# Kernel tuning notes

Hardware: AMD Instinct MI355X
Metric: run time of the kernel (lower is better)

## Reference

```python
"""One inference step (prompt group + sample group, shared weights) of a hybrid decoder layer.

Layer (sandwich-normed, parallel-branch Griffin-style merge):
  h = RMSNorm_pre(x); P = h @ w_in  (single combined input projection, columns split into
      [S5 input u (SSM_WIDTH) | conv h (CONV_WIDTH) | conv gate B | conv gate C | gate_A (D) | gate_B (D)])
  branch A: S5 diagonal complex SSM over groups of 16 channels (64-dim complex state per group,
      ZOH discretisation, associative scan), y = Re(C s) + D u, GELU, GLU to D_MODEL
  branch B: short gated conv  y = W_conv_out( B * conv3( C * h ) )  (causal depthwise width 3)
  m = sigmoid(gate_A) * yA + sigmoid(gate_B) * yB ; x = x + RMSNorm_post(m @ w_o)
  x = x + RMSNorm_post_ffn( SwiGLU( RMSNorm_pre_ffn(x) ) )
16 learned meta tokens are prepended to prompt sequences and dropped from y_prompt.

Inputs:  x_prompt (BATCH, SEQ, D_MODEL), x_sample (DEC_BATCH, DEC_SEQ, D_MODEL),
  state_ssm_re / state_ssm_im (DEPTH, DEC_BATCH, SSM_GROUPS, SSM_STATE),
  state_conv (DEPTH, DEC_BATCH, CONV_K-1, CONV_WIDTH), then weights (leading DEPTH axis).
Output tuple:
  y_prompt (BATCH, SEQ, D_MODEL), y_sample (DEC_BATCH, DEC_SEQ, D_MODEL),
  prompt_ssm_re, prompt_ssm_im (DEPTH, BATCH, SSM_GROUPS, SSM_STATE), prompt_conv (DEPTH, BATCH, CONV_K-1, CONV_WIDTH),
  sample_ssm_re, sample_ssm_im (DEPTH, DEC_BATCH, SSM_GROUPS, SSM_STATE), sample_conv (DEPTH, DEC_BATCH, CONV_K-1, CONV_WIDTH)
"""
import math
import jax, jax.numpy as jnp
from jax import lax

D_MODEL = 4096
BATCH = 4
SEQ = 2048
DEPTH = 1
DEC_BATCH = 128
DEC_SEQ = 8

N_META = 16
SSM_WIDTH = D_MODEL // 2
SSM_GROUP = 16
SSM_GROUPS = SSM_WIDTH // SSM_GROUP
SSM_STATE = 64
CONV_WIDTH = D_MODEL // 2
CONV_K = 3
D_FF = ((8 * D_MODEL + 3 * 256 - 1) // (3 * 256)) * 256
IN_COLS = SSM_WIDTH + 3 * CONV_WIDTH + 2 * D_MODEL
DT_MIN = 0.001
DT_MAX = 0.1
EPS = 1e-6


def rmsnorm(x, g):
    x32 = x.astype(jnp.float32)
    y = x32 * lax.rsqrt(jnp.mean(x32 * x32, axis=-1, keepdims=True) + EPS)
    return (y * g.astype(jnp.float32)).astype(x.dtype)


def _scan_op(left, right):
    a1, b1 = left
    a2, b2 = right
    return a1 * a2, a2 * b1 + b2


def s5_mixer(u, s0_re, s0_im, lam_re, lam_im, log_dt, b_re, b_im, c_re, c_im, d_skip):
    f32 = jnp.float32
    n, l, _ = u.shape
    u32 = u.astype(f32).reshape(n, l, SSM_GROUPS, SSM_GROUP)
    lam = lax.complex(lam_re.astype(f32), lam_im.astype(f32))
    dt = jnp.exp(log_dt.astype(f32))[:, None]
    lam_bar = jnp.exp(lam * dt)
    b_bar = ((lam_bar - 1.0) / lam)[:, :, None] * lax.complex(b_re.astype(f32), b_im.astype(f32))
    bu = jnp.einsum('nlgh,gph->nlgp', u32.astype(jnp.complex64), b_bar)
    s0 = lax.complex(s0_re.astype(f32), s0_im.astype(f32))
    bu = bu.at[:, 0].add(lam_bar * s0)
    a = jnp.broadcast_to(lam_bar, bu.shape)
    _, s = lax.associative_scan(_scan_op, (a, bu), axis=1)
    c = lax.complex(c_re.astype(f32), c_im.astype(f32))
    y = jnp.real(jnp.einsum('nlgp,ghp->nlgh', s, c)) + d_skip.astype(f32).reshape(SSM_GROUPS, SSM_GROUP) * u32
    s_last = s[:, -1]
    return y.reshape(n, l, SSM_WIDTH), jnp.real(s_last), jnp.imag(s_last)


def short_conv_mixer(h, gate_b, gate_c, conv_state, conv_w):
    l = h.shape[1]
    z = gate_c * h
    zp = jnp.concatenate([conv_state.astype(z.dtype), z], axis=1)
    y = conv_w[0] * zp[:, 0:l]
    for k in range(1, CONV_K):
        y = y + conv_w[k] * zp[:, k:k + l]
    return gate_b * y, zp[:, -(CONV_K - 1):]


def trunk_layer(x, s_re, s_im, conv_state, g_pre_mix, w_in, lam_re, lam_im, log_dt, b_re, b_im,
                c_re, c_im, ssm_d, w_glu_v, w_glu_g, conv_w, w_conv_out, w_o, g_post_mix,
                g_pre_ffn, w_ffn_gate, w_ffn_up, w_ffn_down, g_post_ffn):
    hn = rmsnorm(x, g_pre_mix)
    proj = hn @ w_in
    o1 = SSM_WIDTH
    o2 = o1 + CONV_WIDTH
    o3 = o2 + CONV_WIDTH
    o4 = o3 + CONV_WIDTH
    o5 = o4 + D_MODEL
    u = proj[..., :o1]
    ch = proj[..., o1:o2]
    cb = proj[..., o2:o3]
    cc = proj[..., o3:o4]
    ga = proj[..., o4:o5]
    gb = proj[..., o5:]
    y_ssm, ns_re, ns_im = s5_mixer(u, s_re, s_im, lam_re, lam_im, log_dt, b_re, b_im, c_re, c_im, ssm_d)
    y_ssm = jax.nn.gelu(y_ssm).astype(x.dtype)
    y_a = (y_ssm @ w_glu_v) * jax.nn.sigmoid(y_ssm @ w_glu_g)
    y_conv, n_conv = short_conv_mixer(ch, cb, cc, conv_state, conv_w)
    y_b = y_conv @ w_conv_out
    merged = jax.nn.sigmoid(ga) * y_a + jax.nn.sigmoid(gb) * y_b
    x = x + rmsnorm(merged @ w_o, g_post_mix)
    hf = rmsnorm(x, g_pre_ffn)
    f = (jax.nn.silu(hf @ w_ffn_gate) * (hf @ w_ffn_up)) @ w_ffn_down
    x = x + rmsnorm(f, g_post_ffn)
    return x, ns_re, ns_im, n_conv


def setup_inputs(seed: int = 0) -> dict:
    key = jax.random.key(seed)
    ks = jax.random.split(key, 32)
    f32 = jnp.float32

    def nrm(k, shape, scale):
        return jax.random.normal(k, shape, f32) * scale

    def gain(k, shape):
        return 1.0 + 0.02 * jax.random.normal(k, shape, f32)

    n_idx = jnp.arange(SSM_STATE, dtype=f32)
    lam_im = jnp.broadcast_to(math.pi * n_idx, (DEPTH, SSM_GROUPS, SSM_STATE)) + nrm(ks[8], (DEPTH, SSM_GROUPS, SSM_STATE), 0.01)
    return {
        'x_prompt': nrm(ks[0], (BATCH, SEQ, D_MODEL), 1.0),
        'x_sample': nrm(ks[1], (DEC_BATCH, DEC_SEQ, D_MODEL), 1.0),
        'state_ssm_re': nrm(ks[2], (DEPTH, DEC_BATCH, SSM_GROUPS, SSM_STATE), 0.1),
        'state_ssm_im': nrm(ks[3], (DEPTH, DEC_BATCH, SSM_GROUPS, SSM_STATE), 0.1),
        'state_conv': nrm(ks[4], (DEPTH, DEC_BATCH, CONV_K - 1, CONV_WIDTH), 1.0),
        'meta_tokens': nrm(ks[5], (N_META, D_MODEL), 1.0),
        'g_pre_mix': gain(ks[6], (DEPTH, D_MODEL)),
        'w_in': nrm(ks[7], (DEPTH, D_MODEL, IN_COLS), D_MODEL ** -0.5),
        'ssm_lambda_re': -0.5 + nrm(ks[9], (DEPTH, SSM_GROUPS, SSM_STATE), 0.01),
        'ssm_lambda_im': lam_im,
        'ssm_log_dt': jax.random.uniform(ks[10], (DEPTH, SSM_GROUPS), f32, math.log(DT_MIN), math.log(DT_MAX)),
        'ssm_b_re': nrm(ks[11], (DEPTH, SSM_GROUPS, SSM_STATE, SSM_GROUP), (2 * SSM_GROUP) ** -0.5),
        'ssm_b_im': nrm(ks[12], (DEPTH, SSM_GROUPS, SSM_STATE, SSM_GROUP), (2 * SSM_GROUP) ** -0.5),
        'ssm_c_re': nrm(ks[13], (DEPTH, SSM_GROUPS, SSM_GROUP, SSM_STATE), (2 * SSM_STATE) ** -0.5),
        'ssm_c_im': nrm(ks[14], (DEPTH, SSM_GROUPS, SSM_GROUP, SSM_STATE), (2 * SSM_STATE) ** -0.5),
        'ssm_d': nrm(ks[15], (DEPTH, SSM_WIDTH), 1.0),
        'w_glu_v': nrm(ks[16], (DEPTH, SSM_WIDTH, D_MODEL), SSM_WIDTH ** -0.5),
        'w_glu_g': nrm(ks[17], (DEPTH, SSM_WIDTH, D_MODEL), SSM_WIDTH ** -0.5),
        'conv_w': nrm(ks[18], (DEPTH, CONV_K, CONV_WIDTH), CONV_K ** -0.5),
        'w_conv_out': nrm(ks[19], (DEPTH, CONV_WIDTH, D_MODEL), CONV_WIDTH ** -0.5),
        'w_o': nrm(ks[20], (DEPTH, D_MODEL, D_MODEL), D_MODEL ** -0.5),
        'g_post_mix': gain(ks[21], (DEPTH, D_MODEL)),
        'g_pre_ffn': gain(ks[22], (DEPTH, D_MODEL)),
        'w_ffn_gate': nrm(ks[23], (DEPTH, D_MODEL, D_FF), D_MODEL ** -0.5),
        'w_ffn_up': nrm(ks[24], (DEPTH, D_MODEL, D_FF), D_MODEL ** -0.5),
        'w_ffn_down': nrm(ks[25], (DEPTH, D_FF, D_MODEL), D_FF ** -0.5),
        'g_post_ffn': gain(ks[26], (DEPTH, D_MODEL)),
    }


def reference(x_prompt, x_sample, state_ssm_re, state_ssm_im, state_conv, meta_tokens, g_pre_mix, w_in,
              ssm_lambda_re, ssm_lambda_im, ssm_log_dt, ssm_b_re, ssm_b_im, ssm_c_re, ssm_c_im, ssm_d,
              w_glu_v, w_glu_g, conv_w, w_conv_out, w_o, g_post_mix, g_pre_ffn, w_ffn_gate, w_ffn_up,
              w_ffn_down, g_post_ffn):
    nb = x_prompt.shape[0]
    meta = jnp.broadcast_to(meta_tokens.astype(x_prompt.dtype)[None], (nb, N_META, D_MODEL))
    xp = jnp.concatenate([meta, x_prompt], axis=1)
    xs = x_sample
    zero_s = jnp.zeros((nb, SSM_GROUPS, SSM_STATE), jnp.float32)
    zero_c = jnp.zeros((nb, CONV_K - 1, CONV_WIDTH), xp.dtype)
    p_re, p_im, p_cv, s_re, s_im, s_cv = [], [], [], [], [], []
    for i in range(DEPTH):
        lw = (g_pre_mix[i], w_in[i], ssm_lambda_re[i], ssm_lambda_im[i], ssm_log_dt[i], ssm_b_re[i],
              ssm_b_im[i], ssm_c_re[i], ssm_c_im[i], ssm_d[i], w_glu_v[i], w_glu_g[i], conv_w[i],
              w_conv_out[i], w_o[i], g_post_mix[i], g_pre_ffn[i], w_ffn_gate[i], w_ffn_up[i],
              w_ffn_down[i], g_post_ffn[i])
        xp, a_re, a_im, a_cv = trunk_layer(xp, zero_s, zero_s, zero_c, *lw)
        xs, b_re, b_im, b_cv = trunk_layer(xs, state_ssm_re[i], state_ssm_im[i], state_conv[i], *lw)
        p_re.append(a_re)
        p_im.append(a_im)
        p_cv.append(a_cv)
        s_re.append(b_re)
        s_im.append(b_im)
        s_cv.append(b_cv)
    y_prompt = xp[:, N_META:]
    return (y_prompt, xs, jnp.stack(p_re), jnp.stack(p_im), jnp.stack(p_cv),
            jnp.stack(s_re), jnp.stack(s_im), jnp.stack(s_cv))
```

## Files before the change

### kernel.hip

```cpp
#include <hip/hip_runtime.h>
#include <cstdio>
#include <cstdint>
#define MK_N_LAUNCHES 1
namespace pg8 {
#define PG8_LAS __attribute__((address_space(3)))
typedef unsigned short bf16_t;
typedef short bf16x8 __attribute__((ext_vector_type(8)));
typedef float f32x4 __attribute__((ext_vector_type(4)));
typedef unsigned u32x4 __attribute__((ext_vector_type(4)));
constexpr int BM = 256, BK = 64, HALF = 128, HTB = HALF * BK * 2  , STAGE_BYTES = 8 * HTB, NXCD = 8, WGM = 8;

__host__ __device__ __forceinline__ int lds_byte(int r, int c) { const int st = (r >> 4) * 2 + (c >> 5), rr = r & 15, cc = c & 31, ob = rr * 64 + cc * 2; return st * 1024 + (ob ^ (((ob >> 9) & 1) << 5)); }
__host__ __device__ __forceinline__ void stage_rc(int b, int& R, int& C) { const int st = b / 1024, sb = b % 1024, swz = sb ^ (((sb >> 9) & 1) << 5); R = (st >> 1) * 16 + swz / 64; C = (st & 1) * 32 + (swz % 64) / 2; }
__host__ __device__ __forceinline__ int perm32(int rho) { const int n = rho >> 4, i = rho & 15; return 8 * (i >> 2) + 4 * n + (i & 3); }

struct Unit { int pm, pn, kt0, nkt, part; };
struct Gemm { const bf16_t* A; const bf16_t* Bt; int M, N, K; };

__device__ __forceinline__ long long pack_unit(int pm, int pn, int part, int kt0, int nkt) { return (long long)(unsigned)(pm | (pn << 8) | (part << 16) | (kt0 << 20)) | ((long long)nkt << 32); }
__device__ __forceinline__ Unit unpack_unit(long long d) { const unsigned lo = (unsigned)d; Unit u; u.pm = lo & 255; u.pn = (lo >> 8) & 255; u.part = (lo >> 16) & 15; u.kt0 = lo >> 20; u.nkt = (int)(d >> 32); return u; }
template <int M_, int N_, int K_> struct StaticOrderT {
    static constexpr int nM = M_ / BM, nN = N_ / BM, nwg = nM * nN, nktf = K_ / BK, WG = (nM % 6 == 0) ? 6 : WGM;
    int G, c;
    __device__ __forceinline__ void init(int G_, int c_) { G = G_; c = c_; }
    __device__ __forceinline__ long long next(int i) const { const int L = i * G + c; return L >= nwg ? -1ll : map(L); }
    __device__ __forceinline__ int max_units() const { return (nwg + G - 1) / G; }
    __device__ __forceinline__ static long long map(int L) {
        int wgid = L; { constexpr int q = nwg / NXCD, r = nwg % NXCD; const int xcd = wgid % NXCD, off = wgid / NXCD; wgid = (xcd < r ? xcd * (q + 1) : r * (q + 1) + (xcd - r) * q) + off; }
        constexpr int nig = WG * nN; const int gid = wgid / nig, fm = gid * WG, gsz = (nM - fm) < WG ? (nM - fm) : WG;
        return pack_unit(fm + ((wgid % nig) % gsz), (wgid % nig) / gsz, 0, 0, nktf);
    }
};
template <int MW_, int M_, int N_, int K_, int SPLIT> struct TailSplitOrderT {
    typedef StaticOrderT<MW_, N_, K_> WO;
    static constexpr int nMw = MW_ / BM, nN = N_ / BM, nTail = (M_ - MW_) / BM * nN, np = K_ / BK / 2, base = np / SPLIT, rem = np % SPLIT;
    WO W; int nwhole;
    __device__ __forceinline__ void init(int G_, int c_) { W.init(G_, c_); nwhole = c_ < WO::nwg ? (WO::nwg - c_ + G_ - 1) / G_ : 0; }
    __device__ __forceinline__ long long next(int i) const {
        if (i < nwhole) return W.next(i);
        if (i != nwhole || W.c >= nTail * SPLIT) return -1ll;
        const int part = W.c % SPLIT, tu = W.c / SPLIT;
        return pack_unit(nMw + tu / nN, tu % nN, part, 2 * (part * base + (part < rem ? part : rem)), 2 * (base + (part < rem ? 1 : 0)));
    }
    __device__ __forceinline__ int max_units() const { return W.max_units() + 1; }
};
template <int M_, int N_, int K_, int SPLIT, int GRID> struct RoundsTailOrderT {
    typedef StaticOrderT<M_, N_, K_> WO;
    static constexpr int R = WO::nwg / GRID, nTail = WO::nwg % GRID, nkp = K_ / BK / SPLIT;
    static_assert(nTail * SPLIT <= GRID && nkp % 2 == 0 && nkp >= 2 && nkp * SPLIT * BK == K_, "RoundsTailOrderT geometry");
    int c;
    __device__ __forceinline__ void init(int c_) { c = c_; }
    __device__ __forceinline__ long long next(int i) const {
        if (i < R) return WO::map(i * GRID + c);
        if (i != R || c >= nTail * SPLIT) return -1ll;
        const Unit u = unpack_unit(WO::map(R * GRID + c / SPLIT)); const int part = c % SPLIT;
        return pack_unit(u.pm, u.pn, 1 + part, part * nkp, nkp);
    }
    __device__ __forceinline__ int max_units() const { return R + (nTail ? 1 : 0); }
};
__device__ __forceinline__ unsigned cvt_pk_bf16(float lo, float hi) { unsigned r; asm volatile("v_cvt_pk_bf16_f32 %0, %1, %2" : "=v"(r) : "v"(lo), "v"(hi)); return r; }
typedef float f32x2 __attribute__((ext_vector_type(2)));
struct NoHook { __device__ __forceinline__ void operator()() const {} };
typedef int i32x4 __attribute__((ext_vector_type(4)));
template <bool I8> __device__ __forceinline__ f32x4 mma1(bf16x8 b, bf16x8 a, f32x4 c) {
    if constexpr (I8) return __builtin_bit_cast(f32x4, __builtin_amdgcn_mfma_i32_16x16x64_i8(__builtin_bit_cast(i32x4, b), __builtin_bit_cast(i32x4, a), __builtin_bit_cast(i32x4, c), 0, 0, 0));
    else return __builtin_amdgcn_mfma_f32_16x16x32_bf16(b, a, c, 0, 0, 0);
}
template <class Epi, class Sched, bool ALIGN_EPI = false, bool SP2 = false, class Hook = NoHook, bool I8 = false>
__device__ __forceinline__ void gemm_phase(PG8_LAS unsigned char* lds, const Gemm g, const Sched& S, const Epi& E, const Hook& hook = Hook()) {
    const int tid = threadIdx.x, wid = __builtin_amdgcn_readfirstlane(tid >> 6), lane = tid & 63, wr = wid >> 2, wc = wid & 3, fr = lane & 15, fq = lane >> 4;
    const int K = g.K;
    unsigned voffA[2], voffB[2];
#pragma unroll
    for (int i = 0; i < 2; ++i) { int R, C; stage_rc(tid * 16 + i * 8192, R, C); const int Rb = Epi::PERM ? ((R & ~31) + perm32(R & 31)) : R;
        voffA[i] = (unsigned)(R * K + C) * 2u; voffB[i] = (unsigned)(Rb * K + C) * 2u; }
    const size_t kstep = (size_t)(BK * 2);
    const size_t hstep = (size_t)HALF * K * 2;
    const size_t tstep = 2 * hstep;
    const unsigned ldsw = (unsigned)wid * 1024u;
    const int aoff = lds_byte(wr * 64 + fr, fq * 8), boff = lds_byte(wc * 32 + fr, fq * 8);
#define PG8_SA(b, h) (((b) * 2 + (h)) * HTB)
#define PG8_SB(b, h) ((4 + (b) * 2 + (h)) * HTB)
// ... 264 lines not shown
#pragma unroll
        for (int bj = 0; bj < 2; ++bj) { sb[bj][0] = *(const f32x4*)(SB + cq + bj * HALF); sb[bj][1] = *(const f32x4*)(SB + cq + bj * HALF + 4); }
#pragma unroll
        for (int ai = 0; ai < 2; ++ai)
#pragma unroll
            for (int m = 0; m < 4; ++m) { const float sa = SA[row0 + ai * HALF + m * 16];
#pragma unroll
                for (int bj = 0; bj < 2; ++bj)
                    ob.st8(v0 + (unsigned)((ai * HALF + m * 16) * 4096 + bj * HALF), pack8u(sigm4(acc[ai][bj][m][0] * (sb[bj][0] * sa)), sigm4(acc[ai][bj][m][1] * (sb[bj][1] * sa)))); }
    }
};
struct EpiSwiGluI8 {
    static constexpr bool PERM = true, AFTER_DRAIN = false;
    bf16_t* H; f32x4* XS; const float* SA; const float* SB;
    __device__ __forceinline__ void operator()(const f32x4 (&acc)[2][2][4][2], const Unit& u, int wr, int wc, int fr, int fq) const {
        if (u.part != 0) {
            const OutBuf ob(XS, (size_t)192 * 16 * 512 * 16); const unsigned v0 = ((unsigned)blockIdx.x * 16u * 512u + threadIdx.x) * 16u;
#pragma unroll
            for (int ai = 0; ai < 2; ++ai)
#pragma unroll
                for (int bj = 0; bj < 2; ++bj)
#pragma unroll
                    for (int m = 0; m < 4; ++m) ob.st(v0, (unsigned)(((ai * 2 + bj) * 4 + m) * 8192), pack8(acc[ai][bj][m][0], acc[ai][bj][m][1]));
            return;
        }
        const int row0 = u.pm * BM + wr * 64 + fr, col = u.pn * 128 + wc * 32 + 8 * fq, cq = u.pn * BM + wc * 32 + 8 * fq;
        const f32x4 sg0 = *(const f32x4*)(SB + cq), sg1 = *(const f32x4*)(SB + cq + 4), su0 = *(const f32x4*)(SB + cq + HALF), su1 = *(const f32x4*)(SB + cq + HALF + 4);
        const OutBuf ob(H, (size_t)9216 * 11008 * 2); const unsigned v0 = (unsigned)(row0 * 11008 + col) * 2u;
#pragma unroll
        for (int ai = 0; ai < 2; ++ai)
#pragma unroll
            for (int m = 0; m < 4; ++m) { const float sa = SA[row0 + ai * HALF + m * 16];
                const f32x4 g0 = acc[ai][0][m][0] * (sg0 * sa), g1 = acc[ai][0][m][1] * (sg1 * sa);
                ob.st(v0, (unsigned)((ai * HALF + m * 16) * 11008) * 2u, pack8(g0 * sigm4(g0) * (acc[ai][1][m][0] * (su0 * sa)), g1 * sigm4(g1) * (acc[ai][1][m][1] * (su1 * sa)))); }
    }
};
}
constexpr int NWAVES = 8;
constexpr int DM = 4096, NBATCH = 4, SEQ = 2048, NMETA = 16, DBATCH = 128, DSEQ = 8;
constexpr int MP = NBATCH * SEQ, MSMP = DBATCH * DSEQ, M = MP + MSMP;
constexpr int SSMW = 2048, NG = 128, GS = 16, NST = 64, CONVW = 2048, DFF = 11008, INCOLS = 16384;
constexpr int NMETACOLS = 6144;
constexpr float EPS = 1e-6f;
#ifndef MK_N_LAUNCHES
#define MK_N_LAUNCHES 1
#endif
constexpr int N_PHASES = 12;
#ifndef MK_NCONV
#define MK_NCONV 0
#endif
#ifndef MK_P7_TAIL
#define MK_P7_TAIL 1
#endif
#ifndef MK_DN_CONV
#define MK_DN_CONV 11008
#endif
#ifndef MK_DN_P2
#define MK_DN_P2 11008
#endif
constexpr int DN_CONV = MK_DN_CONV, DN_P2 = MK_DN_P2;
constexpr int NCONV = MK_NCONV;
constexpr int N_LAUNCHES = MK_N_LAUNCHES;

constexpr size_t OUT_Y = 0, OUT_PRE = (size_t)M * DM, OUT_PIM = OUT_PRE + NBATCH * NG * NST, OUT_PCV = OUT_PIM + NBATCH * NG * NST,
                 OUT_SRE = OUT_PCV + NBATCH * 2 * CONVW, OUT_SIM = OUT_SRE + (size_t)DBATCH * NG * NST, OUT_SCV = OUT_SIM + (size_t)DBATCH * NG * NST,
                 OUT_END = OUT_SCV + (size_t)DBATCH * 2 * CONVW;

constexpr size_t MiB = 1u << 20;
constexpr size_t WS_CTL = 0, CTL_ZERO_BYTES = 64 * 1024;
constexpr size_t WS_LB = 1 * MiB;
constexpr size_t WS_BB = WS_LB + 256 * 1024;
constexpr size_t WS_PM = WS_BB + 1 * MiB;
constexpr size_t WS_HNM = WS_PM + 384 * 1024;
constexpr size_t WS_SMETA = WS_HNM + 128 * 1024;
constexpr size_t WS_SS1 = 3 * MiB;
constexpr size_t WS_SS2 = WS_SS1 + (size_t)M * 64 * 4;
constexpr size_t WS_WIN = 8 * MiB;
constexpr size_t WS_WGLU = WS_WIN + (size_t)INCOLS * DM * 2;
constexpr size_t WS_WCO = WS_WGLU + (size_t)2 * DM * SSMW * 2;
constexpr size_t WS_WO = WS_WCO + (size_t)DM * CONVW * 2;
constexpr size_t WS_WUP = WS_WO + (size_t)DM * DM * 2;
constexpr size_t WS_WDN = WS_WUP + (size_t)2 * DFF * DM * 2;
constexpr size_t WS_ACT = WS_WDN + (size_t)DM * DFF * 2;
constexpr size_t A36 = (size_t)M * 2048 * 2, A72 = 2 * A36;
constexpr size_t WS_R0 = WS_ACT;
constexpr size_t WS_R1 = WS_R0 + A72;
constexpr size_t WS_R2 = WS_R1 + A72;
constexpr size_t WS_R3 = WS_R2 + A36;
constexpr size_t WS_R4 = WS_R3 + A72;
constexpr size_t WS_R5 = WS_R4 + A72;
constexpr size_t WS_R6 = WS_R5 + A72;
constexpr size_t WS_END = WS_R6 + 2 * A72;
constexpr size_t WS_FR = WS_R6;
constexpr int NFRAG = 84;
constexpr size_t WS_H = WS_R1;
static_assert(WS_SS2 + (size_t)M * 64 * 4 <= WS_WIN && WS_SMETA + 64 * 1024 <= WS_SS1, "small region");
static_assert(WS_H + (size_t)M * DFF * 2 <= WS_R5, "H overlay");
static_assert(WS_END <= 1024 * MiB, "workspace budget");
constexpr int CW_BAR = 1024;
static_assert((CW_BAR + 5504) * 4 <= (int)CTL_ZERO_BYTES, "barrier words inside the memset region");

constexpr int RING_OFF = 0, RING_BYTES = 131072;
constexpr int SSM_WB = 32 * 528;
constexpr int TOT_OFF = 8 * SSM_WB;
constexpr int MISC_OFF = 147456 - 256;
static_assert(TOT_OFF + 8192 <= MISC_OFF && RING_BYTES <= MISC_OFF, "LDS map");
constexpr int LDS_BYTES = 147456;

#define GAS __attribute__((address_space(1)))
#define LAS __attribute__((address_space(3)))
typedef unsigned short bf16;
typedef unsigned v4u __attribute__((ext_vector_type(4)));
typedef unsigned v2u __attribute__((ext_vector_type(2)));
// ... 72 lines not shown
            XB_SPIN(xb_ld(&bar[XB_XGEN(b.x)]) == gen, bar);
            __builtin_amdgcn_fence(__ATOMIC_ACQUIRE, "agent");
            asm volatile("s_waitcnt vmcnt(0)" ::: "memory");
        }
    }
    __syncthreads();
}
__device__ __forceinline__ void xcd_local_sync(const XcdBarrier& b) {
    asm volatile("" ::: "memory"); __builtin_amdgcn_s_barrier(); asm volatile("" ::: "memory");
    if (threadIdx.x == 0) {
        unsigned* bar = b.bar; unsigned nloc = b.st[0], nx = b.st[1];
        if (nloc == 0u) { xcd_barrier_complete(bar, b.x, nloc, nx); b.st[0] = nloc; b.st[1] = nx; }
        const unsigned old = xb_add(&bar[XB_LSUB(b.x)], 1u), gen = old / nloc;
        if (old + 1u == (gen + 1u) * nloc) xb_add(&bar[XB_LGEN(b.x)], 1u);
        else XB_SPIN(xb_ld(&bar[XB_LGEN(b.x)]) == gen, bar);
    }
    asm volatile("" ::: "memory"); __builtin_amdgcn_s_barrier(); asm volatile("" ::: "memory");
}
struct XcdSyncHook { XcdBarrier b; __device__ __forceinline__ void operator()() const { xcd_local_sync(b); } };
__device__ __forceinline__ float wave_sum(float v) {
#pragma unroll
    for (int o = 1; o < 64; o <<= 1) v += __shfl_xor(v, o);
    return v;
}
__device__ __forceinline__ float gelu_tanh(float x) {
    const float y = 0.7978845608028654f * (x + 0.044715f * x * x * x);
    const float e = __builtin_amdgcn_exp2f(2.885390081777927f * y);
    const float th = 1.0f - 2.0f * __builtin_amdgcn_rcpf(e + 1.0f);
    return 0.5f * x * (1.0f + th);
}
#ifndef MK_NT_COPY
#define MK_NT_COPY 1
#endif
#ifndef MK_WDROP
#define MK_WDROP 0
#endif
__device__ __forceinline__ unsigned f2bfw(float f) { unsigned u = __builtin_bit_cast(unsigned, f); const int sh = 16 + MK_WDROP; return ((u + ((1u << (sh - 1)) - 1u) + ((u >> sh) & 1u)) >> sh) << MK_WDROP; }
__device__ __forceinline__ unsigned pk2w(float lo, float hi) { return MK_WDROP ? (f2bfw(lo) | (f2bfw(hi) << 16)) : pk2(lo, hi); }
template <bool NT = false> __device__ __forceinline__ void p0_transpose_item(const float* W, int Nsrc, int c0, bf16* WT, int K, int r0, int k0, LAS unsigned* scr, int lane) {
    const float* src = W + (size_t)k0 * Nsrc + c0 + lane;
    float v[64];
#pragma unroll
    for (int i = 0; i < 64; ++i) v[i] = __builtin_nontemporal_load(src + (size_t)i * Nsrc);
#pragma unroll
    for (int i = 0; i < 32; ++i) scr[i * 66 + lane] = pk2w(v[2 * i], v[2 * i + 1]);
    LDS_WAIT(); asm volatile("" ::: "memory");
    const int c = lane & 7;
#pragma unroll
    for (int j = 0; j < 8; ++j) { const int n = (lane >> 3) + 8 * j; const LAS unsigned* s = scr + (4 * c) * 66 + n;
        v4u o; o.x = s[0]; o.y = s[66]; o.z = s[132]; o.w = s[198];
        GAS v4u* d = (GAS v4u*)(WT + (size_t)(r0 + n) * K + k0 + 8 * c); if (NT) __builtin_nontemporal_store(o, d); else *d = o; }
    LDS_WAIT(); asm volatile("" ::: "memory");
}
__device__ __forceinline__ unsigned q8pack(f32x4 v) {
    unsigned w = 0u;
    w = __builtin_amdgcn_cvt_pk_u8_f32(__builtin_rintf(v.x + 128.0f), 0, w); w = __builtin_amdgcn_cvt_pk_u8_f32(__builtin_rintf(v.y + 128.0f), 1, w);
    w = __builtin_amdgcn_cvt_pk_u8_f32(__builtin_rintf(v.z + 128.0f), 2, w); w = __builtin_amdgcn_cvt_pk_u8_f32(__builtin_rintf(v.w + 128.0f), 3, w);
    return w ^ 0x80808080u;
}
__device__ __forceinline__ void rms_row_to_bf16(const float* xrow, const float* g, bf16* orow, signed char* q8row, float* q8scale, int lane) {
    const GAS f32x4* xr = (const GAS f32x4*)xrow + lane; const GAS f32x4* gr = (const GAS f32x4*)g + lane;
    f32x4 v[16]; float s = 0.f;
#pragma unroll
    for (int j = 0; j < 16; ++j) { v[j] = xr[64 * j]; s += (v[j].x * v[j].x + v[j].y * v[j].y) + (v[j].z * v[j].z + v[j].w * v[j].w); }
    const float rstd = 1.0f / sqrtf(wave_sum(s) * (1.0f / DM) + EPS);
    GAS v2u* o8 = (GAS v2u*)orow + lane; float amax = 0.f;
#pragma unroll
    for (int j = 0; j < 16; ++j) { const f32x4 gv = gr[64 * j]; v[j] = v[j] * rstd * gv; v2u o; o.x = pk2(v[j].x, v[j].y); o.y = pk2(v[j].z, v[j].w); o8[64 * j] = o;
        amax = fmaxf(amax, fmaxf(fmaxf(fabsf(v[j].x), fabsf(v[j].y)), fmaxf(fabsf(v[j].z), fabsf(v[j].w)))); }
    if (q8row) {
#pragma unroll
        for (int o = 1; o < 64; o <<= 1) amax = fmaxf(amax, __shfl_xor(amax, o));
        const float qs = amax > 0.f ? 127.0f / amax : 0.f;
        if (lane == 0) *q8scale = amax * (1.0f / 127.0f);
        GAS unsigned* q4 = (GAS unsigned*)q8row + lane;
#pragma unroll
        for (int j = 0; j < 16; ++j) q4[64 * j] = q8pack(v[j] * qs);
    }
}

__device__ __forceinline__ void q8_strip(const float* W, int Nsrc, int c0, signed char* WT8, float* SB, int r0, LAS unsigned char* lds, int wave, int lane) {
    LAS float* red = (LAS float*)(lds + 12288); LAS unsigned* scr = (LAS unsigned*)(lds + wave * 16384);
    const float* src = W + (size_t)(wave * 512) * Nsrc + c0 + lane;
    float amax = 0.f;
    for (int t = 0; t < 8; ++t) { float v[64];
#pragma unroll
        for (int i = 0; i < 64; ++i) v[i] = src[(size_t)(t * 64 + i) * Nsrc];
#pragma unroll
        for (int i = 0; i < 64; ++i) amax = fmaxf(amax, fabsf(v[i])); }
    red[wave * 64 + lane] = amax;
    __syncthreads();
    float cmax = 0.f;
#pragma unroll
    for (int w = 0; w < 8; ++w) cmax = fmaxf(cmax, red[w * 64 + lane]);
    const float qs = cmax > 0.f ? 127.0f / cmax : 0.f;
    if (wave == 0) SB[r0 + lane] = cmax * (1.0f / 127.0f);
    for (int t = 0; t < 8; ++t) { float v[64];
#pragma unroll
        for (int i = 0; i < 64; ++i) v[i] = src[(size_t)(t * 64 + i) * Nsrc];
#pragma unroll
        for (int i = 0; i < 16; ++i) scr[i * 66 + lane] = q8pack((f32x4){v[4 * i] * qs, v[4 * i + 1] * qs, v[4 * i + 2] * qs, v[4 * i + 3] * qs});
        LDS_WAIT(); asm volatile("" ::: "memory");
        const int c = lane & 3;
#pragma unroll
        for (int jj = 0; jj < 4; ++jj) { const int n = (lane >> 2) + 16 * jj; const LAS unsigned* sq = scr + (4 * c) * 66 + n;
            v4u o; o.x = sq[0]; o.y = sq[66]; o.z = sq[132]; o.w = sq[198];
// ... 226 lines not shown
#pragma unroll
                    for (int i = 0; i < 8; ++i) { const int hp = kb + i; float x = 0.f; if (t >= ks) { x = MT[((t - ks) << 8) + (h << 4) + hp]; if (t == ks && h == hp) x += DD[h]; } v[i] = x; }
                } else { const int fg = f - 52, rb = fg >> 3, ks = fg & 7, t = 2 * rb + (row >> 4), h = row & 15;
#pragma unroll
                    for (int i = 0; i < 8; ++i) { const int q = 16 * ks + kb + i, p = q & 63; const float cr = CR[h * 64 + p], ci = CI[h * 64 + p], lr = LPR[(t + 1) * 64 + p], li = LPI[(t + 1) * 64 + p];
                        v[i] = (q < 64) ? (cr * lr - ci * li) : -(cr * li + ci * lr); }
                }
                v4u o; o.x = pk2(v[0], v[1]); o.y = pk2(v[2], v[3]); o.z = pk2(v[4], v[5]); o.w = pk2(v[6], v[7]);
                *(GAS v4u*)(FRg + (size_t)pr * 16) = o;
            }
            __syncthreads();
        }
        LAS unsigned* scr = (LAS unsigned*)(lds + RING_OFF + wave * 16384);
        if (bx >= G - NG) { const int st = bx - (G - NG);
            q8_strip(w_in, INCOLS, 8192 + 64 * st, WT_IN8, SBIN, 64 * st, lds + RING_OFF, wave, lane); }
        constexpr int I_IN = (DM / 64) * (8192 / 64);
        for (int it = gw; it < I_IN; it += NGW) {
            const int nblk = 8192 / 64, kb = it / nblk, nb = it % nblk, r0 = nb * 64; int c0;
            if (r0 < 2048) c0 = r0;
            else if (r0 < 6144) { const int q = r0 - 2048; c0 = (((q >> 7) & 1) ? 6144 : 2048) + 128 * (q >> 8) + (q & 127); }
            else if (r0 < 8192) c0 = 4096 + (r0 - 6144);
            else c0 = r0;
            p0_transpose_item(w_in, INCOLS, c0, WT_IN, DM, r0, kb * 64, scr, lane);
        }
        for (int it = gw; it < 2 * (DFF / 256) * (DM / 64); it += NGW) {
            const int kc = it / (2 * (DFF / 256)), sp = it % (2 * (DFF / 256)), sel = sp / (DFF / 256), c0 = (sp % (DFF / 256)) * 256 + 4 * lane;
            const GAS f32x4* src = (const GAS f32x4*)((sel ? w_ffn_up : w_ffn_gate) + (size_t)(kc * 64) * DFF + c0);
            f32x4 mx = (f32x4){0.f, 0.f, 0.f, 0.f};
#pragma unroll
            for (int t = 0; t < 4; ++t) { f32x4 v[16];
#pragma unroll
                for (int i = 0; i < 16; ++i) v[i] = __builtin_nontemporal_load(src + (size_t)(t * 16 + i) * (DFF / 4));
#pragma unroll
                for (int i = 0; i < 16; ++i) { mx.x = fmaxf(mx.x, fabsf(v[i].x)); mx.y = fmaxf(mx.y, fabsf(v[i].y)); mx.z = fmaxf(mx.z, fabsf(v[i].z)); mx.w = fmaxf(mx.w, fabsf(v[i].w)); } }
            *(GAS f32x4*)(AMX + (size_t)kc * (2 * DFF) + 256 * (c0 >> 7) + 128 * sel + (c0 & 127)) = mx; }
        for (int m = gw; m < M + NMETA; m += NGW) {
            const float* xr = m < MP ? x_prompt + (size_t)m * DM : (m < M ? x_sample + (size_t)(m - MP) * DM : meta + (size_t)(m - M) * DM);
            bf16* orow = m < M ? HN + (size_t)m * DM : HNM + (size_t)(m - M) * DM;
            rms_row_to_bf16(xr, g_pre_mix, orow, m < M ? HN8 + (size_t)m * DM : nullptr, SAH + (m < M ? m : 0), lane);
        }
        if (BOTH(0)) GRID_BAR();
    }

    if (IN(1)) {
      const int GG = G - NCONV;
      if (NCONV == 0 || bx >= GG) {
        const int cw0 = NCONV ? (bx - GG) * NWAVES + wave : gw, cwn = NCONV ? NCONV * NWAVES : NGW;
        const float* w_glu_v = in_ptr(16); const float* w_glu_g = in_ptr(17); const float* w_conv_out = in_ptr(19); const float* w_o = in_ptr(20);
        const float* w_ffn_gate = in_ptr(23); const float* w_ffn_up = in_ptr(24); const float* w_ffn_down = in_ptr(25);
#ifdef MK_PROBE_C2
        for (int rep = 0; rep < 2; ++rep) {
#endif
        constexpr int I_UP = (2 * DFF / 64) * (DM / 256), I_GLU = (SSMW / 256) * (2 * DM / 64), I_CO = (CONVW / 256) * (DM / 64), I_O = (DM / 256) * (DM / 64);
        constexpr int NITEMS = I_UP + I_GLU + I_CO + I_O + DN_CONV;
        for (int it = cw0; it < NITEMS; it += cwn) {
            int r = it;
            if (r < I_UP) { const int ch = r / (2 * DFF / 64), st = r % (2 * DFF / 64), r0 = st * 64; float cmax = 0.f;
#pragma unroll
                for (int c = 0; c < DM / 64; ++c) cmax = fmaxf(cmax, AMX[c * (2 * DFF) + r0 + lane]);
                if (ch == 0) SB[r0 + lane] = cmax * (1.0f / 127.0f);
                q8_run<4>(((r0 >> 7) & 1) ? w_ffn_up : w_ffn_gate, DFF, 128 * (r0 >> 8) + (r0 & 127), WT_UP8, r0, ch * 256, cmax > 0.f ? 127.0f / cmax : 0.f, lane); continue; } r -= I_UP;
            if (r < I_GLU) { const int nblk = 2 * DM / 64, kb = r / nblk, nb = r % nblk, r0 = nb * 64; const int c0 = 128 * (r0 >> 8) + (r0 & 127);
                { LAS unsigned* scr = (LAS unsigned*)(lds + RING_OFF + wave * 16384); for (int t = 0; t < 4; ++t) p0_transpose_item<MK_NT_COPY != 0>(((r0 >> 7) & 1) ? w_glu_g : w_glu_v, DM, c0, WT_GLU, SSMW, r0, kb * 256 + 64 * t, scr, lane); } continue; } r -= I_GLU;
            if (r < I_CO) { const int nblk = DM / 64, kb = r / nblk, nb = r % nblk; { LAS unsigned* scr = (LAS unsigned*)(lds + RING_OFF + wave * 16384); for (int t = 0; t < 4; ++t) p0_transpose_item<MK_NT_COPY != 0>(w_conv_out, DM, nb * 64, WT_CO, CONVW, nb * 64, kb * 256 + 64 * t, scr, lane); } continue; } r -= I_CO;
            if (r < I_O) { const int nblk = DM / 64, kb = r / nblk, nb = r % nblk; { LAS unsigned* scr = (LAS unsigned*)(lds + RING_OFF + wave * 16384); for (int t = 0; t < 4; ++t) p0_transpose_item<MK_NT_COPY != 0>(w_o, DM, nb * 64, WT_O, DM, nb * 64, kb * 256 + 64 * t, scr, lane); } continue; } r -= I_O;
            { LAS unsigned* scr = (LAS unsigned*)(lds + RING_OFF + wave * 16384); const int nblk = DM / 64, kb = r / nblk, nb = r % nblk; p0_transpose_item<MK_NT_COPY != 0>(w_ffn_down, DM, nb * 64, WT_DN, DFF, nb * 64, kb * 64, scr, lane); }
        }
#ifdef MK_PROBE_C2
        }
#endif
      }
      if (NCONV == 0) __syncthreads();
      if (NCONV == 0 || bx < GG) {
        LAS float* red = (LAS float*)(lds + RING_OFF);
        for (int t = bx; t < NMETACOLS / 16; t += GG) {
            const int n0 = t * 16, kbase = wave * 512;
            const bf16* ap = HNM + (size_t)(lane & 15) * DM + kbase + 8 * (lane >> 4);
            const bf16* bp = WT_IN + (size_t)(n0 + (lane & 15)) * DM + kbase + 8 * (lane >> 4);
            f32x4 acc = (f32x4){0.f, 0.f, 0.f, 0.f};
#pragma unroll 4
            for (int k = 0; k < 512; k += 32) { const bf16x8 af = *(const GAS bf16x8*)(ap + k), bf = *(const GAS bf16x8*)(bp + k);
                acc = __builtin_amdgcn_mfma_f32_16x16x32_bf16(af, bf, acc, 0, 0, 0); }
#pragma unroll
            for (int r = 0; r < 4; ++r) red[(wave * 4 + r) * 64 + lane] = acc[r];
            __syncthreads();
            LAS float* pmt = red + 2048;
            if (tid < 256) { const int r = tid >> 6; float s = 0.f;
#pragma unroll
                for (int w = 0; w < 8; ++w) s += red[(w * 4 + r) * 64 + lane];
                PM[(size_t)(4 * (lane >> 4) + r) * NMETACOLS + n0 + (lane & 15)] = s; pmt[(4 * (lane >> 4) + r) * 16 + (lane & 15)] = s; }
            __syncthreads();
            if (t < NG && wave == 0) {
                const int gp = t * 64 + lane; const float lbr = LB[gp], lbi = LB[8192 + gp]; float bbr[16], bbi[16], sr = 0.f, si = 0.f;
#pragma unroll
                for (int h = 0; h < 16; ++h) { bbr[h] = BB[gp * 16 + h]; bbi[h] = BB[131072 + gp * 16 + h]; }
                for (int tau = 0; tau < NMETA; ++tau) { float br = 0.f, bi = 0.f;
#pragma unroll
                    for (int h = 0; h < 16; ++h) { const float uu = pmt[tau * 16 + h]; br = fmaf(bbr[h], uu, br); bi = fmaf(bbi[h], uu, bi); }
                    const float nr = lbr * sr - lbi * si + br, ni = lbr * si + lbi * sr + bi; sr = nr; si = ni; }
                SMETA[gp] = sr; SMETA[8192 + gp] = si;
            }
        }
        __syncthreads();
#ifdef MK_PROBE_G2
        for (int rep = 0; rep < 2; ++rep) {
#endif
        { pg8::Gemm g{(const bf16*)HN8, (const bf16*)WT_IN8, M, 8192, DM / 2}; typedef pg8::StaticOrderT<M, 8192, DM / 2> SO; SO S; S.init(GG, bx);
          pg8::EpiGateI8 E{SGA, SGB, SAH, SBIN};
          pg8::gemm_phase<pg8::EpiGateI8, SO, true, true, pg8::NoHook, true>(lds + RING_OFF, g, S, E); }
        { pg8::Gemm g{HN, WT_IN, M, 8192, DM}; typedef pg8::StaticOrderT<M, 8192, DM> SO; SO S; S.init(GG, NCONV ? bx : (bx + G / 2) % G);
          pg8::EpiProj E{U, Z, CB, SGA, SGB};
          pg8::gemm_phase<pg8::EpiProj, SO, true, true>(lds + RING_OFF, g, S, E); }
#ifdef MK_PROBE_G2
        }
#endif
      }
        if (BOTH(1)) GRID_BAR();
    }

// ... 4 lines not shown
            for (int it = bx; it < NBATCH * NG; it += G) {
                const int g = __builtin_amdgcn_readfirstlane(G == 256 ? 64 * ((bx >> 2) & 1) + 32 * (it >> 8) + (bx >> 3) : it >> 2), b = __builtin_amdgcn_readfirstlane(it & 3);
                ssm_tile<true>(wb, (LAS float*)(lds + TOT_OFF + par * 4096), U, YS, ws + WS_FR + (size_t)g * NFRAG * 1024, LB, SMETA, st_re, st_im, out, g, b, b * SEQ + 256 * wave, wave, lane);
                par ^= 1; }
            for (int it = bx; it < NG / 2; it += G) {
                const int g = __builtin_amdgcn_readfirstlane(2 * it + (wave >> 2)), tile = wave & 3;
                ssm_tile<false>(wb, (LAS float*)(lds + TOT_OFF), U, YS, ws + WS_FR + (size_t)g * NFRAG * 1024, LB, SMETA, st_re, st_im, out, g, 32 * tile, MP + 256 * tile, wave, lane); }
            if (bx >= NG / 2) {
                const float* st_cv = in_ptr(4); const float* conv_w = in_ptr(18);
            const int nthr = (G - NG / 2) * NWAVES * 64, t0 = ((bx - NG / 2) * NWAVES + wave) * 64 + lane;
            for (int it = t0; it < M * (CONVW / 8); it += nthr) {
                const int row = it >> 8, c = (it & 255) * 8;
                float z1[8], z2[8];
                const v4u z0w = *(const GAS v4u*)(Z + (size_t)row * CONVW + c), cbw = *(const GAS v4u*)(CB + (size_t)row * CONVW + c);
                int t; const float* sv1 = nullptr; const float* sv2 = nullptr; int m1 = -1, m2 = -1;
                if (row < MP) { t = row & (SEQ - 1); if (t < 1) m1 = 15; if (t < 2) m2 = 14 + t; }
                else { const int sI = row - MP, b = sI >> 3; t = sI & 7; if (t < 1) sv1 = st_cv + (size_t)(b * 2 + 1) * CONVW + c; if (t < 2) sv2 = st_cv + (size_t)(b * 2 + t) * CONVW + c; }
                if (t >= 1) { const v4u w = *(const GAS v4u*)(Z + (size_t)(row - 1) * CONVW + c); z1[0] = bflo(w.x); z1[1] = bfhi(w.x); z1[2] = bflo(w.y); z1[3] = bfhi(w.y); z1[4] = bflo(w.z); z1[5] = bfhi(w.z); z1[6] = bflo(w.w); z1[7] = bfhi(w.w); }
                else if (sv1) {
#pragma unroll
                    for (int e = 0; e < 8; ++e) z1[e] = sv1[e]; }
                else {
#pragma unroll
                    for (int e = 0; e < 8; ++e) { const int cc = c + e, q = 2048 + (cc >> 7) * 256 + (cc & 127); z1[e] = PM[(size_t)m1 * NMETACOLS + q] * PM[(size_t)m1 * NMETACOLS + q + 128]; } }
                if (t >= 2) { const v4u w = *(const GAS v4u*)(Z + (size_t)(row - 2) * CONVW + c); z2[0] = bflo(w.x); z2[1] = bfhi(w.x); z2[2] = bflo(w.y); z2[3] = bfhi(w.y); z2[4] = bflo(w.z); z2[5] = bfhi(w.z); z2[6] = bflo(w.w); z2[7] = bfhi(w.w); }
                else if (sv2) {
#pragma unroll
                    for (int e = 0; e < 8; ++e) z2[e] = sv2[e]; }
                else {
#pragma unroll
                    for (int e = 0; e < 8; ++e) { const int cc = c + e, q = 2048 + (cc >> 7) * 256 + (cc & 127); z2[e] = PM[(size_t)m2 * NMETACOLS + q] * PM[(size_t)m2 * NMETACOLS + q + 128]; } }
                const float z0[8] = {bflo(z0w.x), bfhi(z0w.x), bflo(z0w.y), bfhi(z0w.y), bflo(z0w.z), bfhi(z0w.z), bflo(z0w.w), bfhi(z0w.w)};
                const float cbv[8] = {bflo(cbw.x), bfhi(cbw.x), bflo(cbw.y), bfhi(cbw.y), bflo(cbw.z), bfhi(cbw.z), bflo(cbw.w), bfhi(cbw.w)};
                float y[8];
#pragma unroll
                for (int e = 0; e < 8; ++e) y[e] = cbv[e] * (conv_w[c + e] * z2[e] + conv_w[CONVW + c + e] * z1[e] + conv_w[2 * CONVW + c + e] * z0[e]);
                v4u o; o.x = pk2(y[0], y[1]); o.y = pk2(y[2], y[3]); o.z = pk2(y[4], y[5]); o.w = pk2(y[6], y[7]);
                *(GAS v4u*)(YC + (size_t)row * CONVW + c) = o;
            }
            for (int it = t0; it < (NBATCH + DBATCH) * 2 * CONVW; it += nthr) {
                const int c = it & (CONVW - 1), k = (it >> 11) & 1, sq = it >> 12;
                if (sq < NBATCH) out[OUT_PCV + (size_t)(sq * 2 + k) * CONVW + c] = bf1(Z[(size_t)(sq * SEQ + SEQ - 2 + k) * CONVW + c]);
                else { const int b = sq - NBATCH; out[OUT_SCV + (size_t)(b * 2 + k) * CONVW + c] = bf1(Z[(size_t)(MP + b * DSEQ + DSEQ - 2 + k) * CONVW + c]); }
            }
            }
        }
        if (BOTH(2)) GRID_BAR();
    }

    if (IN(3)) {
        pg8::Gemm g{YS, WT_GLU, M, 2 * DM, SSMW}; typedef pg8::StaticOrderT<M, 2 * DM, SSMW> SO; SO S; S.init(G, bx);
        pg8::EpiGlu E{SGA, M1};
        pg8::gemm_phase<pg8::EpiGlu, SO, true, true>(lds + RING_OFF, g, S, E);
        if (bx >= G / 2) {
            if (DN_P2 < (DFF / 64) * (DM / 64)) { const float* w_ffn_down = in_ptr(25); LAS unsigned* scr = (LAS unsigned*)(lds + RING_OFF + wave * 16384); constexpr int I_DN = (DFF / 64) * (DM / 64);
              for (int it = DN_P2 + ((bx - G / 2) * NWAVES + wave); it < I_DN; it += (G - G / 2) * NWAVES) { const int nblk = DM / 64, kb = it / nblk, nb = it % nblk;
                  p0_transpose_item<MK_NT_COPY != 0>(w_ffn_down, DM, nb * 64, WT_DN, DFF, nb * 64, kb * 64, scr, lane); } }
        }
        if (BOTH(3)) GRID_BAR();
    }
    if (IN(4)) {
        pg8::Gemm g{YC, WT_CO, M, DM, CONVW}; typedef pg8::TailSplitOrderT<MP, M, DM, CONVW, 4> SO; SO S; S.init(G, bx);
        pg8::EpiConvOut E{SGB, M1, MG, XT, MP, MSMP};
        pg8::gemm_phase<pg8::EpiConvOut, SO, true, true>(lds + RING_OFF, g, S, E);
        if (BOTH(4)) GRID_BAR();
    }
    if (IN(5)) {
        for (int it = gw; it < 2 * MSMP; it += NGW) {
            const int r = it >> 1, cbase = (it & 1) * 2048; const size_t ro = (size_t)(MP + r) * DM + cbase;
            const GAS v4u* xp = (const GAS v4u*)(XT + (size_t)r * DM + cbase) + lane;
            const GAS v4u* m1 = (const GAS v4u*)(M1 + ro) + lane; const GAS v2u* sg = (const GAS v2u*)((const GAS unsigned char*)SGB + ro) + lane; GAS v4u* mg = (GAS v4u*)(MG + ro) + lane;
#pragma unroll
            for (int j = 0; j < 4; ++j) { f32x4 a0, a1; pg8::unpack8(xp[64 * j], a0, a1);
#pragma unroll
                for (int p = 1; p < 4; ++p) { f32x4 c0, c1; pg8::unpack8(xp[64 * j + (size_t)p * MSMP * DM / 8], c0, c1); a0 = a0 + c0; a1 = a1 + c1; }
                f32x4 b0, b1, s0, s1; pg8::unpack8(m1[64 * j], b0, b1); { const v2u w = sg[64 * j]; pg8::u32x2 w2; w2.x = w.x; w2.y = w.y; pg8::unpack8u(w2, s0, s1); }
                mg[64 * j] = pg8::pack8(b0 + s0 * a0, b1 + s1 * a1); }
        }
        if (BOTH(5)) GRID_BAR();
    }
    if (IN(6)) {
        pg8::Gemm g{MG, WT_O, M, DM, DM}; typedef pg8::TailSplitOrderT<MP, M, DM, DM, 4> SO; SO S; S.init(G, bx);
        pg8::EpiBf16Parts E{OB, XT, MP, MSMP};
        pg8::gemm_phase<pg8::EpiBf16Parts, SO, true, true>(lds + RING_OFF, g, S, E);
        if (BOTH(6)) GRID_BAR();
    }
    if (IN(7)) {
        const float* x_prompt = in_ptr(0); const float* x_sample = in_ptr(1); const float* g_post_mix = in_ptr(21); const float* g_pre_ffn = in_ptr(22);
        for (int m = gw; m < M; m += NGW) {
            const GAS f32x4* xr = (const GAS f32x4*)(m < MP ? x_prompt + (size_t)m * DM : x_sample + (size_t)(m - MP) * DM) + 2 * lane;
            const GAS f32x4* g1 = (const GAS f32x4*)g_post_mix + 2 * lane; const GAS f32x4* g2 = (const GAS f32x4*)g_pre_ffn + 2 * lane;
            GAS v4u* ob = (GAS v4u*)(OB + (size_t)m * DM) + lane;
            f32x4 v[8][2]; float s = 0.f;
            if (m < MP) {
#pragma unroll
                for (int j = 0; j < 8; ++j) pg8::unpack8(ob[64 * j], v[j][0], v[j][1]);
            } else {
                const GAS v4u* xp = (const GAS v4u*)(XT + (size_t)(m - MP) * DM) + lane;
#pragma unroll
                for (int j = 0; j < 8; ++j) { f32x4 a0, a1; pg8::unpack8(xp[64 * j], a0, a1);
#pragma unroll
                    for (int p = 1; p < 4; ++p) { f32x4 c0, c1; pg8::unpack8(xp[64 * j + (size_t)p * MSMP * DM / 8], c0, c1); a0 = a0 + c0; a1 = a1 + c1; }
                    pg8::unpack8(pg8::pack8(a0, a1), v[j][0], v[j][1]); }
            }
#pragma unroll
            for (int j = 0; j < 8; ++j)
#pragma unroll
                for (int q = 0; q < 2; ++q) s += (v[j][q].x * v[j][q].x + v[j][q].y * v[j][q].y) + (v[j][q].z * v[j][q].z + v[j][q].w * v[j][q].w);
            const float rstd = 1.0f / sqrtf(wave_sum(s) * (1.0f / DM) + EPS);
            s = 0.f;
#pragma unroll
// ... 133 lines not shown
```

Measured before the change: 3.410 ms.

## Replace per-64 weight transpose with vectorized double-buffered LDS transpose routine

Weight fp32-to-bf16 transposes for the GLU, conv-out, output and FFN-down matrices now go through a new routine. Each lane loads float4 vectors instead of scalars and the next 64-row slab is prefetched while the current one is written out through LDS. The FFN-down items are regrouped into 128-row chunks, and the dead code that deferred part of the down transpose into phase 3 is removed. The static tile order also drops the special 6-row grouping case and always uses WGM. The aim is fewer, wider global loads and better latency hiding in the weight-prep phase, at the cost of higher register pressure from the two 16-entry float4 buffers.

```diff
diff --git a/kernel.hip b/kernel.hip
--- a/kernel.hip
+++ b/kernel.hip
@@ -20,14 +20,14 @@
 __device__ __forceinline__ long long pack_unit(int pm, int pn, int part, int kt0, int nkt) { return (long long)(unsigned)(pm | (pn << 8) | (part << 16) | (kt0 << 20)) | ((long long)nkt << 32); }
 __device__ __forceinline__ Unit unpack_unit(long long d) { const unsigned lo = (unsigned)d; Unit u; u.pm = lo & 255; u.pn = (lo >> 8) & 255; u.part = (lo >> 16) & 15; u.kt0 = lo >> 20; u.nkt = (int)(d >> 32); return u; }
 template <int M_, int N_, int K_> struct StaticOrderT {
-    static constexpr int nM = M_ / BM, nN = N_ / BM, nwg = nM * nN, nktf = K_ / BK, WG = (nM % 6 == 0) ? 6 : WGM;
+    static constexpr int nM = M_ / BM, nN = N_ / BM, nwg = nM * nN, nktf = K_ / BK;
     int G, c;
     __device__ __forceinline__ void init(int G_, int c_) { G = G_; c = c_; }
     __device__ __forceinline__ long long next(int i) const { const int L = i * G + c; return L >= nwg ? -1ll : map(L); }
     __device__ __forceinline__ int max_units() const { return (nwg + G - 1) / G; }
     __device__ __forceinline__ static long long map(int L) {
         int wgid = L; { constexpr int q = nwg / NXCD, r = nwg % NXCD; const int xcd = wgid % NXCD, off = wgid / NXCD; wgid = (xcd < r ? xcd * (q + 1) : r * (q + 1) + (xcd - r) * q) + off; }
-        constexpr int nig = WG * nN; const int gid = wgid / nig, fm = gid * WG, gsz = (nM - fm) < WG ? (nM - fm) : WG;
+        constexpr int nig = WGM * nN; const int gid = wgid / nig, fm = gid * WGM, gsz = (nM - fm) < WGM ? (nM - fm) : WGM;
         return pack_unit(fm + ((wgid % nig) % gsz), (wgid % nig) / gsz, 0, 0, nktf);
     }
 };
@@ -398,13 +398,6 @@
 #ifndef MK_P7_TAIL
 #define MK_P7_TAIL 1
 #endif
-#ifndef MK_DN_CONV
-#define MK_DN_CONV 11008
-#endif
-#ifndef MK_DN_P2
-#define MK_DN_P2 11008
-#endif
-constexpr int DN_CONV = MK_DN_CONV, DN_P2 = MK_DN_P2;
 constexpr int NCONV = MK_NCONV;
 constexpr int N_LAUNCHES = MK_N_LAUNCHES;
 
@@ -583,6 +576,24 @@
         GAS v4u* d = (GAS v4u*)(WT + (size_t)(r0 + n) * K + k0 + 8 * c); if (NT) __builtin_nontemporal_store(o, d); else *d = o; }
     LDS_WAIT(); asm volatile("" ::: "memory");
 }
+#define TL_LOAD(v, t) do { _Pragma("unroll") for (int i = 0; i < 16; ++i) v[i] = __builtin_nontemporal_load(src + (size_t)((t) * 64 + i) * (size_t)(Nsrc >> 2)); __builtin_amdgcn_sched_barrier(0); } while (0)
+#define TL_EMIT(v, t) do { _Pragma("unroll") for (int e = 0; e < 4; ++e) { v4u o0, o1; \
+        o0.x = pk2w(v[0][e], v[1][e]); o0.y = pk2w(v[2][e], v[3][e]); o0.z = pk2w(v[4][e], v[5][e]); o0.w = pk2w(v[6][e], v[7][e]); \
+        o1.x = pk2w(v[8][e], v[9][e]); o1.y = pk2w(v[10][e], v[11][e]); o1.z = pk2w(v[12][e], v[13][e]); o1.w = pk2w(v[14][e], v[15][e]); \
+        LAS v4u* w_ = (LAS v4u*)(scr + (4 * q + e) * 144 + 32 * h); w_[0] = o0; w_[1] = o1; } \
+        LDS_WAIT(); asm volatile("" ::: "memory"); \
+        _Pragma("unroll") for (int j = 0; j < 8; ++j) { const int n = (lane >> 3) + 8 * j; const v4u o = *(const LAS v4u*)(scr + n * 144 + 16 * (lane & 7)); \
+            GAS v4u* d = (GAS v4u*)(WT + (size_t)(r0 + n) * K + k0 + (t) * 64 + 8 * (lane & 7)); if (NTS) __builtin_nontemporal_store(o, d); else *d = o; } \
+        LDS_WAIT(); asm volatile("" ::: "memory"); } while (0)
+template <int NT, bool NTS> __device__ __forceinline__ void tr_lds(const float* W, int Nsrc, int c0, bf16* WT, int K, int r0, int k0, LAS unsigned char* scr, int lane) {
+    const int q = lane & 15, h = lane >> 4;
+    const GAS f32x4* src = (const GAS f32x4*)(W + (size_t)(k0 + 16 * h) * Nsrc + c0 + 4 * q);
+    f32x4 va[16], vb[16]; TL_LOAD(va, 0);
+#pragma unroll
+    for (int t = 0; t < NT; t += 2) { if (t + 1 < NT) TL_LOAD(vb, t + 1); TL_EMIT(va, t); if (t + 1 < NT) { if (t + 2 < NT) TL_LOAD(va, t + 2); TL_EMIT(vb, t + 1); } }
+}
+#undef TL_LOAD
+#undef TL_EMIT
 __device__ __forceinline__ unsigned q8pack(f32x4 v) {
     unsigned w = 0u;
     w = __builtin_amdgcn_cvt_pk_u8_f32(__builtin_rintf(v.x + 128.0f), 0, w); w = __builtin_amdgcn_cvt_pk_u8_f32(__builtin_rintf(v.y + 128.0f), 1, w);
@@ -915,7 +926,7 @@
         for (int rep = 0; rep < 2; ++rep) {
 #endif
         constexpr int I_UP = (2 * DFF / 64) * (DM / 256), I_GLU = (SSMW / 256) * (2 * DM / 64), I_CO = (CONVW / 256) * (DM / 64), I_O = (DM / 256) * (DM / 64);
-        constexpr int NITEMS = I_UP + I_GLU + I_CO + I_O + DN_CONV;
+        constexpr int I_DN = (DFF / 128) * (DM / 64), NITEMS = I_UP + I_GLU + I_CO + I_O + I_DN;
         for (int it = cw0; it < NITEMS; it += cwn) {
             int r = it;
             if (r < I_UP) { const int ch = r / (2 * DFF / 64), st = r % (2 * DFF / 64), r0 = st * 64; float cmax = 0.f;
@@ -924,10 +935,10 @@
                 if (ch == 0) SB[r0 + lane] = cmax * (1.0f / 127.0f);
                 q8_run<4>(((r0 >> 7) & 1) ? w_ffn_up : w_ffn_gate, DFF, 128 * (r0 >> 8) + (r0 & 127), WT_UP8, r0, ch * 256, cmax > 0.f ? 127.0f / cmax : 0.f, lane); continue; } r -= I_UP;
             if (r < I_GLU) { const int nblk = 2 * DM / 64, kb = r / nblk, nb = r % nblk, r0 = nb * 64; const int c0 = 128 * (r0 >> 8) + (r0 & 127);
-                { LAS unsigned* scr = (LAS unsigned*)(lds + RING_OFF + wave * 16384); for (int t = 0; t < 4; ++t) p0_transpose_item<MK_NT_COPY != 0>(((r0 >> 7) & 1) ? w_glu_g : w_glu_v, DM, c0, WT_GLU, SSMW, r0, kb * 256 + 64 * t, scr, lane); } continue; } r -= I_GLU;
-            if (r < I_CO) { const int nblk = DM / 64, kb = r / nblk, nb = r % nblk; { LAS unsigned* scr = (LAS unsigned*)(lds + RING_OFF + wave * 16384); for (int t = 0; t < 4; ++t) p0_transpose_item<MK_NT_COPY != 0>(w_conv_out, DM, nb * 64, WT_CO, CONVW, nb * 64, kb * 256 + 64 * t, scr, lane); } continue; } r -= I_CO;
-            if (r < I_O) { const int nblk = DM / 64, kb = r / nblk, nb = r % nblk; { LAS unsigned* scr = (LAS unsigned*)(lds + RING_OFF + wave * 16384); for (int t = 0; t < 4; ++t) p0_transpose_item<MK_NT_COPY != 0>(w_o, DM, nb * 64, WT_O, DM, nb * 64, kb * 256 + 64 * t, scr, lane); } continue; } r -= I_O;
-            { LAS unsigned* scr = (LAS unsigned*)(lds + RING_OFF + wave * 16384); const int nblk = DM / 64, kb = r / nblk, nb = r % nblk; p0_transpose_item<MK_NT_COPY != 0>(w_ffn_down, DM, nb * 64, WT_DN, DFF, nb * 64, kb * 64, scr, lane); }
+                tr_lds<4, MK_NT_COPY != 0>(((r0 >> 7) & 1) ? w_glu_g : w_glu_v, DM, c0, WT_GLU, SSMW, r0, kb * 256, lds + RING_OFF + wave * 16384, lane); continue; } r -= I_GLU;
+            if (r < I_CO) { const int nblk = DM / 64, kb = r / nblk, nb = r % nblk; tr_lds<4, MK_NT_COPY != 0>(w_conv_out, DM, nb * 64, WT_CO, CONVW, nb * 64, kb * 256, lds + RING_OFF + wave * 16384, lane); continue; } r -= I_CO;
+            if (r < I_O) { const int nblk = DM / 64, kb = r / nblk, nb = r % nblk; tr_lds<4, MK_NT_COPY != 0>(w_o, DM, nb * 64, WT_O, DM, nb * 64, kb * 256, lds + RING_OFF + wave * 16384, lane); continue; } r -= I_O;
+            { const int nblk = DM / 64, kb = r / nblk, nb = r % nblk; tr_lds<2, MK_NT_COPY != 0>(w_ffn_down, DM, nb * 64, WT_DN, DFF, nb * 64, kb * 128, lds + RING_OFF + wave * 16384, lane); }
         }
 #ifdef MK_PROBE_C2
         }
@@ -1038,11 +1049,6 @@
         pg8::Gemm g{YS, WT_GLU, M, 2 * DM, SSMW}; typedef pg8::StaticOrderT<M, 2 * DM, SSMW> SO; SO S; S.init(G, bx);
         pg8::EpiGlu E{SGA, M1};
         pg8::gemm_phase<pg8::EpiGlu, SO, true, true>(lds + RING_OFF, g, S, E);
-        if (bx >= G / 2) {
-            if (DN_P2 < (DFF / 64) * (DM / 64)) { const float* w_ffn_down = in_ptr(25); LAS unsigned* scr = (LAS unsigned*)(lds + RING_OFF + wave * 16384); constexpr int I_DN = (DFF / 64) * (DM / 64);
-              for (int it = DN_P2 + ((bx - G / 2) * NWAVES + wave); it < I_DN; it += (G - G / 2) * NWAVES) { const int nblk = DM / 64, kb = it / nblk, nb = it % nblk;
-                  p0_transpose_item<MK_NT_COPY != 0>(w_ffn_down, DM, nb * 64, WT_DN, DFF, nb * 64, kb * 64, scr, lane); } }
-        }
         if (BOTH(3)) GRID_BAR();
     }
     if (IN(4)) {
```

Result: no change. 3.385 ms (-0.7%).
